# Performance work log

Hardware: AMD Instinct MI355X
Metric: run time of the kernel (lower is better)

The kernel has to match this reference:

```python
import jax, jax.numpy as jnp
from jax import lax

D_MODEL = 2048
BATCH = 32
SEQ = 256
DEPTH = 4
DEC_BATCH = 2
DEC_SEQ = 1024
PAST_LEN = 512

GRID_W = 64
A_GROUPS = 8
A_GROUP_DIM = 128
A_WIDTH = A_GROUPS * A_GROUP_DIM
A_CHUNK = 128
B_HEADS = 8
B_HEAD_DIM = 128
B_WIDTH = B_HEADS * B_HEAD_DIM
NB_ROWS_MAX = 8
NB_COLS = 16
ROPE_THETA = 10000.0
CTX_Q_BLOCK = 128
C_HEADS = 8
C_KEY_DIM = 128
C_VAL_DIM = 128
C_FWIDTH = C_HEADS * C_KEY_DIM
C_VWIDTH = C_HEADS * C_VAL_DIM
C_CHUNK = 32
D_FF = -(-8 * D_MODEL // (3 * 256)) * 256
NORM_EPS = 1e-6
NEG_INF = -1e30
IN_SIZES = (A_WIDTH, A_WIDTH, B_WIDTH, B_WIDTH, B_WIDTH, C_FWIDTH, C_FWIDTH, C_FWIDTH,
            C_VWIDTH, C_VWIDTH, D_MODEL, D_MODEL, D_MODEL)
IN_WIDTH = sum(IN_SIZES)


def rmsnorm(x, g=None):
    xf = x.astype(jnp.float32)
    y = xf * lax.rsqrt(jnp.mean(xf * xf, -1, keepdims=True) + NORM_EPS)
    if g is not None:
        y = y * g.astype(jnp.float32)
    return y.astype(x.dtype)


def layernorm_plain(x):
    xf = x.astype(jnp.float32)
    mu = jnp.mean(xf, -1, keepdims=True)
    var = jnp.mean(jnp.square(xf - mu), -1, keepdims=True)
    return ((xf - mu) * lax.rsqrt(var + NORM_EPS)).astype(x.dtype)


def split_cols(z):
    out, start = [], 0
    for size in IN_SIZES:
        out.append(z[..., start:start + size])
        start += size
    return out


def ada_mod(cond, w_ada_l, b_ada_l):
    m = jax.nn.silu(cond) @ w_ada_l + b_ada_l
    return jnp.split(m[:, None, :], 6, axis=-1)


def axial_rope(x):
    n, hd = x.shape[1], x.shape[-1]
    ax = hd // 2
    pos = jnp.arange(n)
    inv = ROPE_THETA ** (-jnp.arange(0, ax, 2, dtype=jnp.float32) / ax)

    def rot(xa, p):
        ang = p.astype(jnp.float32)[:, None] * inv[None, :]
        ang = jnp.concatenate([ang, ang], -1)[None, :, None, :]
        x1, x2 = jnp.split(xa, 2, axis=-1)
        return xa * jnp.cos(ang) + jnp.concatenate([-x2, x1], -1) * jnp.sin(ang)

    xf = x.astype(jnp.float32)
    out = jnp.concatenate([rot(xf[..., :ax], pos // GRID_W), rot(xf[..., ax:], pos % GRID_W)], -1)
    return out.astype(x.dtype)


def chunk_mlp(u, v, w_s, b_s):
    bsz, n, _ = u.shape
    u = jax.nn.gelu(u)
    v = layernorm_plain(jax.nn.gelu(v))
    vr = v.reshape(bsz, n // A_CHUNK, A_CHUNK, A_GROUPS, A_GROUP_DIM)
    z = jnp.einsum('gts,bnsgc->bntgc', w_s, vr) + b_s.T[:, :, None]
    return u * z.reshape(bsz, n, A_WIDTH)


def ctx_attention(q, k, v):
    bsz, n, h, hd = q.shape
    scale = hd ** -0.5
    qb = q.reshape(bsz, n // CTX_Q_BLOCK, CTX_Q_BLOCK, h, hd).swapaxes(0, 1)

    def block(q_blk):
        s = jnp.einsum('bqhd,blhd->bhql', q_blk, k).astype(jnp.float32) * scale
        p = jax.nn.softmax(s, axis=-1).astype(v.dtype)
        return jnp.einsum('bhql,blhd->bqhd', p, v)

    return lax.map(block, qb).swapaxes(0, 1).reshape(bsz, n, h, hd)


def nbhd_attention(q, k, v, k_ctx, v_ctx, rpb):
    bsz, n, h, hd = q.shape
    rows = n // GRID_W
    wr = min(NB_ROWS_MAX, rows)
    scale = hd ** -0.5
    grid = lambda t: t.reshape(bsz, rows, GRID_W, h, hd)
    qg, kg, vg = grid(q), grid(k), grid(v)
    cols = jnp.arange(GRID_W)
    c_start = jnp.clip(cols - NB_COLS // 2, 0, GRID_W - NB_COLS)
    col_ok = (cols[None, :] >= c_start[:, None]) & (cols[None, :] < c_start[:, None] + NB_COLS)
    dc_idx = jnp.clip(cols[None, :] - cols[:, None] + NB_COLS - 1, 0, 2 * NB_COLS - 2)
    rpb_cols = rpb[:, :, dc_idx]
    n_loc = wr * GRID_W

    def row_block(r):
        r_start = jnp.clip(r - wr // 2, 0, rows - wr)
        q_r = lax.dynamic_index_in_dim(qg, r, axis=1, keepdims=False)
        k_r = lax.dynamic_slice_in_dim(kg, r_start, wr, axis=1)
        v_r = lax.dynamic_slice_in_dim(vg, r_start, wr, axis=1)
        dr_idx = r_start + jnp.arange(wr) - r + NB_ROWS_MAX - 1
        bias = jnp.take(rpb_cols, dr_idx, axis=1).transpose(0, 2, 1, 3).astype(jnp.float32)
        s_loc = jnp.einsum('bqhd,bjkhd->bhqjk', q_r, k_r).astype(jnp.float32) * scale + bias[None]
        s_loc = jnp.where(col_ok[:, None, :], s_loc, NEG_INF)
        s_ctx = jnp.einsum('bqhd,blhd->bhql', q_r, k_ctx).astype(jnp.float32) * scale
        s = jnp.concatenate([s_loc.reshape(bsz, h, GRID_W, n_loc), s_ctx], -1)
        p = jax.nn.softmax(s, axis=-1).astype(v.dtype)
        p_loc = p[..., :n_loc].reshape(bsz, h, GRID_W, wr, GRID_W)
        return (jnp.einsum('bhqjk,bjkhd->bqhd', p_loc, v_r)
                + jnp.einsum('bhql,blhd->bqhd', p[..., n_loc:], v_ctx))

    o = lax.map(row_block, jnp.arange(rows))
    return o.swapaxes(0, 1).reshape(bsz, n, h, hd)


def hgrn_lower_bounds(lb_logits):
    p = jax.nn.softmax(lb_logits.astype(jnp.float32), axis=1)
    cs = jnp.cumsum(p, axis=1)
    return cs - cs[:, :1]


def hgrn_gates(z, lb):
    zf = z.astype(jnp.float32)
    log_f = jnp.logaddexp(jnp.log(lb), jnp.log1p(-lb) + jax.nn.log_sigmoid(zf))
    k = (1.0 - lb) * jax.nn.sigmoid(-zf)
    return log_f, k


def hgrn_scan(q, k, v, log_f, s0):
    bsz, n, h, _ = q.shape
    dv = v.shape[-1]
    nch = n // C_CHUNK

    def chunks(t):
        return t.astype(jnp.float32).reshape(bsz, nch, C_CHUNK, h, t.shape[-1]).swapaxes(0, 1)

    causal = jnp.tril(jnp.ones((C_CHUNK, C_CHUNK), dtype=bool))[None, :, :, None, None]

    def step(state, xs):
        qc, kc, vc, lf = xs
        b = jnp.cumsum(lf, axis=1)
        o_inter = jnp.einsum('bthd,bhde->bthe', qc * jnp.exp(b), state)
        decay = jnp.exp(jnp.where(causal, b[:, :, None] - b[:, None, :], -jnp.inf))
        attn = jnp.einsum('bthd,bshd,btshd->bhts', qc, kc, decay)
        o_intra = jnp.einsum('bhts,bshe->bthe', attn, vc)
        b_last = b[:, -1]
        state = (jnp.exp(b_last)[..., None] * state
                 + jnp.einsum('bshd,bshe->bhde', kc * jnp.exp(b_last[:, None] - b), vc))
        return state, o_inter + o_intra

    s_fin, o = lax.scan(step, s0.astype(jnp.float32), (chunks(q), chunks(k), chunks(v), chunks(log_f)))
    return o.swapaxes(0, 1).reshape(bsz, n, h, dv), s_fin


def hgrn_bidir(q, k_f, k_b, log_f_f, log_f_b, v, s0_f, s0_b):
    o_f, s_f = hgrn_scan(q, k_f, v, log_f_f, s0_f)
    rev = lambda t: jnp.flip(t, axis=1)
    o_b, s_b = hgrn_scan(rev(q), rev(k_b), rev(v), rev(log_f_b), s0_b)
    return o_f + rev(o_b), s_f, s_b


def swiglu(h, w_i, w_o):
    up, gate = jnp.split(h @ w_i, 2, axis=-1)
    return (jax.nn.silu(gate) * up) @ w_o


def trunk_layer(x, cond, p, lb, l, ctx):
    bsz, n, _ = x.shape
    sh1, sc1, g1, sh2, sc2, g2 = ada_mod(cond, p['w_ada'][l], p['b_ada'][l])
    gains = p['norm_g'][l]
    h = rmsnorm(x, gains[0]) * (1.0 + sc1) + sh1
    (a_u, a_v, b_q, b_k, b_v, c_q, c_ff, c_fb, c_i, c_g,
     gt_a, gt_b, gt_c) = split_cols(h @ p['w_in'][l])
    y_a = chunk_mlp(a_u, a_v, p['a_w'][l], p['a_b'][l])
    heads = lambda t: t.reshape(bsz, n, B_HEADS, B_HEAD_DIM)
    q, k, v = heads(b_q), heads(b_k), heads(b_v)
    if ctx is None:
        o_b = ctx_attention(q, k, v)
        s0_f = jnp.zeros((bsz, C_HEADS, C_KEY_DIM, C_VAL_DIM), jnp.float32)
        s0_b = s0_f
    else:
        k_ctx, v_ctx, s0_f, s0_b = ctx
        o_b = nbhd_attention(axial_rope(q), axial_rope(k), v, k_ctx, v_ctx, p['rpb'][l])
    y_b = o_b.reshape(bsz, n, B_WIDTH)
    chead = lambda t, d: t.reshape(bsz, n, C_HEADS, d)
    log_f_f, k_f = hgrn_gates(c_ff, lb[0, l])
    log_f_b, k_b = hgrn_gates(c_fb, lb[1, l])
    o_c, s_f, s_b = hgrn_bidir(chead(jax.nn.silu(c_q), C_KEY_DIM), chead(k_f, C_KEY_DIM), chead(k_b, C_KEY_DIM),
                               chead(log_f_f, C_KEY_DIM), chead(log_f_b, C_KEY_DIM), chead(c_i, C_VAL_DIM),
                               s0_f, s0_b)
    y_c = rmsnorm(o_c).reshape(bsz, n, C_VWIDTH).astype(x.dtype) * jax.nn.silu(c_g)
    merged = (jax.nn.sigmoid(gt_a) * (y_a @ p['w_up_a'][l])
              + jax.nn.sigmoid(gt_b) * (y_b @ p['w_up_b'][l])
              + jax.nn.sigmoid(gt_c) * (y_c @ p['w_up_c'][l]))
    x = x + g1 * rmsnorm(merged @ p['w_out'][l], gains[1])
    h2 = rmsnorm(x, gains[2]) * (1.0 + sc2) + sh2
    x = x + g2 * rmsnorm(swiglu(h2, p['w_ffn_in'][l], p['w_ffn_out'][l]), gains[3])
    if ctx is None:
        return x, (k, v, jnp.stack([s_f, s_b], axis=1))
    return x, None


def setup_inputs(seed: int = 0) -> dict:
    key = jax.random.key(seed)
    ks = jax.random.split(key, 22)
    nrm = lambda kk, shape, s: jax.random.normal(kk, shape, jnp.float32) * s
    return {
        'x_prompt': nrm(ks[0], (BATCH, SEQ, D_MODEL), 1.0),
        'x_sample': nrm(ks[1], (DEC_BATCH, DEC_SEQ, D_MODEL), 1.0),
        'cache_attn_k': nrm(ks[2], (DEC_BATCH, DEPTH, PAST_LEN, B_HEADS, B_HEAD_DIM), 1.0),
        'cache_attn_v': nrm(ks[3], (DEC_BATCH, DEPTH, PAST_LEN, B_HEADS, B_HEAD_DIM), 1.0),
# ... rest of the reference not shown
```

## Files before the change

### kernel.hip

```cpp
#include <hip/hip_runtime.h>
#include <cstdio>
#include <cstdint>
namespace pg8 {
#define PG8_LAS __attribute__((address_space(3)))
typedef unsigned short bf16_t;
typedef short bf16x8 __attribute__((ext_vector_type(8)));
typedef float f32x4 __attribute__((ext_vector_type(4)));
typedef unsigned u32x4 __attribute__((ext_vector_type(4)));
constexpr int BM = 256, BK = 64, HALF = 128, HTB = HALF * BK * 2  , STAGE_BYTES = 8 * HTB, NXCD = 8, WGM = 8;

__host__ __device__ __forceinline__ int lds_byte(int r, int c) { const int st = (r >> 4) * 2 + (c >> 5), rr = r & 15, cc = c & 31, ob = rr * 64 + cc * 2; return st * 1024 + (ob ^ (((ob >> 9) & 1) << 5)); }
__host__ __device__ __forceinline__ void stage_rc(int b, int& R, int& C) { const int st = b / 1024, sb = b % 1024, swz = sb ^ (((sb >> 9) & 1) << 5); R = (st >> 1) * 16 + swz / 64; C = (st & 1) * 32 + (swz % 64) / 2; }
__host__ __device__ __forceinline__ int perm32(int rho) { const int n = rho >> 4, i = rho & 15; return 8 * (i >> 2) + 4 * n + (i & 3); }

struct Unit { int pm, pn, kq; };
struct SplitOrder {
    int G, c;
    __host__ __device__ void init(int G_, int c_) { G = G_; c = c_; }
    __host__ __device__ bool next(int i, Unit& u) const { const long L = (long)i * G + c; if (L >= 256) return false; const int t = (int)L >> 2; u.kq = (int)L & 3; u.pm = t & 7; u.pn = t >> 3; return true; }
    __device__ __forceinline__ void a_ready(const Unit&) const {}
    __device__ __forceinline__ void done(const Unit&) const {}
};
struct Gemm { const bf16_t* A; const bf16_t* Bt; int M, N, K, lda, ldb, koff; };

// ... 208 lines not shown
__device__ __forceinline__ unsigned xb_add(unsigned* p, unsigned v) { return __hip_atomic_fetch_add(p, v, __ATOMIC_RELAXED, __HIP_MEMORY_SCOPE_AGENT); }
__device__ __forceinline__ unsigned xb_xcc_id() { return (unsigned)__builtin_amdgcn_s_getreg((3 << 11) | 20) & 0xFu; }
#define XB_SPIN(cond, bar) do { unsigned _sp = 0; while (cond) { __builtin_amdgcn_s_sleep(1); \
    if ((++_sp & 255u) == 0u) { if (xb_ld(&(bar)[XB_TMO])) break; if (_sp > XB_SPIN_CAP) { atomicAdd(&(bar)[XB_TMO], 1u); break; } } } } while (0)
struct XcdBarrier { unsigned* bar; unsigned x; volatile LAS unsigned* st; };
__device__ __forceinline__ XcdBarrier xcd_barrier_post(unsigned* bar, volatile LAS unsigned* st) {
    XcdBarrier b; b.bar = bar; b.x = xb_xcc_id(); b.st = st;
    if (threadIdx.x == 0) (void)xb_add(&bar[XB_XCNT(b.x)], 1u);
    return b;
}
__device__ __forceinline__ void xcd_barrier_complete(unsigned* bar, unsigned x, unsigned& nloc, unsigned& nx) {
    const unsigned G = gridDim.x * gridDim.y * gridDim.z;
    unsigned sum, cnt, mine, sp = 0u;
    for (;;) {
        sum = 0u; cnt = 0u; mine = 0u;
#pragma unroll
        for (unsigned j = 0; j < 16; ++j) { const unsigned c = xb_ld(&bar[XB_XCNT(j)]); sum += c; cnt += (c > 0u) ? 1u : 0u; mine = (j == x) ? c : mine; }
        if (sum == G) break;
        __builtin_amdgcn_s_sleep(1);
        if ((++sp & 255u) == 0u) { if (xb_ld(&bar[XB_TMO])) break; if (sp > XB_SPIN_CAP) { atomicAdd(&bar[XB_TMO], 1u); break; } }
    }
    nloc = mine > 0u ? mine : 1u; nx = cnt > 0u ? cnt : 1u;
}
__device__ __forceinline__ void xcd_barrier(const XcdBarrier& b) {
    asm volatile("s_waitcnt vmcnt(0)" ::: "memory");
    __syncthreads();
    if (threadIdx.x == 0) {
        unsigned* bar = b.bar;
        __builtin_amdgcn_s_waitcnt(0);
        unsigned nloc = b.st[0], nx = b.st[1];
        if (nloc == 0u) { xcd_barrier_complete(bar, b.x, nloc, nx); b.st[0] = nloc; b.st[1] = nx; }
        const unsigned old = xb_add(&bar[XB_XSUB(b.x)], 1u);
        const unsigned gen = old / nloc;
        if (old + 1u == (gen + 1u) * nloc) {
            __builtin_amdgcn_fence(__ATOMIC_RELEASE, "agent");
            asm volatile("s_waitcnt vmcnt(0)" ::: "memory");
            const unsigned og = xb_add(&bar[XB_TOP], 1u);
            const unsigned tg = og / nx;
            if (og + 1u == (tg + 1u) * nx) xb_add(&bar[XB_TOPGEN], 1u);
            else XB_SPIN(xb_ld(&bar[XB_TOPGEN]) == tg, bar);
            __builtin_amdgcn_fence(__ATOMIC_ACQUIRE, "agent");
            xb_add(&bar[XB_XGEN(b.x)], 1u);
            asm volatile("s_waitcnt vmcnt(0)" ::: "memory");
        } else {
            XB_SPIN(xb_ld(&bar[XB_XGEN(b.x)]) == gen, bar);
            __builtin_amdgcn_fence(__ATOMIC_ACQUIRE, "agent");
            asm volatile("s_waitcnt vmcnt(0)" ::: "memory");
        }
    }
    __syncthreads();
}

struct EpiIn {
    static constexpr bool PERM = true, AFTER_DRAIN = false, HOOK = false; static constexpr int H1 = -1, H2 = -1;
    bf16* Z; float* LOGF; const float* lbp  ; float* outK; float* outV;
    template <int KIND>
    __device__ __forceinline__ void body(const f32x4 (&acc)[2][2][4][2], const pg8::Unit& u, int wr, int wc, int fr, int fq) const {
        const int row0 = u.pm * 256 + wr * 64 + fr, colt = u.pn * 256 + wc * 32 + 8 * fq;
        const int seg = u.pn >> 2;
#pragma unroll
        for (int ai = 0; ai < 2; ++ai)
#pragma unroll
            for (int m = 0; m < 4; ++m) {
                const int row = row0 + ai * 128 + m * 16;
                bf16* zrow = Z + (size_t)row * INW + colt;
#pragma unroll
                for (int bj = 0; bj < 2; ++bj) {
                    float v[8];
#pragma unroll
                    for (int j = 0; j < 4; ++j) { v[j] = acc[ai][bj][m][0][j]; v[4 + j] = acc[ai][bj][m][1][j]; }
                    if (KIND == 5) {
                        const int c2 = colt + bj * 128 - 6144;
                        const float* lb = lbp + (seg - 6) * 4096 + (c2 & 1023);
                        float o[8];
#pragma unroll
                        for (int j = 0; j < 8; ++j) { const float b = lb[j]; o[j] = logf(b + (1.0f - b) * sigmoidf_(v[j])); }
                        float* dst = LOGF + (size_t)row * 2048 + c2;
                        *(f32x4*)dst = (f32x4){o[0], o[1], o[2], o[3]}; *(f32x4*)(dst + 4) = (f32x4){o[4], o[5], o[6], o[7]};
                    } else {
                        if (KIND == 4) {
                            if (row < NCTX) { float* dst = (seg == 3 ? outK : outV) + ((size_t)(row >> 8) * 1024 + (row & 255)) * 1024 + (colt + bj * 128 - (seg == 3 ? 3072 : 4096));
                                *(f32x4*)dst = (f32x4){v[0], v[1], v[2], v[3]}; *(f32x4*)(dst + 4) = (f32x4){v[4], v[5], v[6], v[7]}; }
                        }
                        if (KIND == 1) {
#pragma unroll
                            for (int j = 0; j < 8; ++j) v[j] = gelu_tanh_(v[j]);
                        }
                        if (KIND == 2) {
#pragma unroll
                            for (int j = 0; j < 8; ++j) v[j] = siluf_(v[j]);
                        }
                        if (KIND == 3) {
#pragma unroll
                            for (int j = 0; j < 8; ++j) v[j] = sigmoidf_(v[j]);
                        }
                        *(v4u*)(zrow + bj * 128) = pack8(v);
                    }
                }
                asm volatile("" ::: "memory");
            }
    }
    __device__ __forceinline__ void operator()(const f32x4 (&acc)[2][2][4][2], const pg8::Unit& u, int wr, int wc, int fr, int fq) const {
        const int seg = u.pn >> 2;
        if (seg >= 10) body<3>(acc, u, wr, wc, fr, fq);
        else if (seg == 0 || seg == 1) body<1>(acc, u, wr, wc, fr, fq);
        else if (seg == 5 || seg == 9) body<2>(acc, u, wr, wc, fr, fq);
        else if (seg == 3 || seg == 4) body<4>(acc, u, wr, wc, fr, fq);
        else if (seg == 6 || seg == 7) body<5>(acc, u, wr, wc, fr, fq);
        else body<0>(acc, u, wr, wc, fr, fq);
    }
};
struct EpiUpK {
    static constexpr bool PERM = true, AFTER_DRAIN = false, HOOK = true; static constexpr int H1 = 16, H2 = 32;
    const bf16* Zg  ; bf16* MG;
    __device__ __forceinline__ void hook(f32x4 (&acc)[2][2][4][2], const pg8::Unit& u, int t, int wr, int wc, int fr, int fq) const {
        int frl = fr, fql = fq; asm volatile("" : "+v"(frl), "+v"(fql));
        const int row0 = u.pm * 256 + wr * 64 + frl, colt = u.pn * 256 + wc * 32 + 8 * fql;
        const bf16* zn = Zg + (t == 16 ? 0 : 2048);
#pragma unroll
        for (int ai = 0; ai < 2; ++ai) {
            v4u nw[4][2], dw[4][2];
#pragma unroll
            for (int m = 0; m < 4; ++m)
#pragma unroll
                for (int bj = 0; bj < 2; ++bj) { const size_t ro = (size_t)(row0 + ai * 128 + m * 16) * INW + colt + bj * 128; nw[m][bj] = *(const v4u*)(zn + ro); dw[m][bj] = *(const v4u*)(zn + 2048 + ro); }
#pragma unroll
            for (int m = 0; m < 4; ++m)
#pragma unroll
                for (int bj = 0; bj < 2; ++bj) {
                    float gn[8], gd[8]; unpack8(nw[m][bj], gn); unpack8(dw[m][bj], gd);
#pragma unroll
                    for (int j = 0; j < 4; ++j) { acc[ai][bj][m][0][j] *= gn[j] * __builtin_amdgcn_rcpf(gd[j]); acc[ai][bj][m][1][j] *= gn[4 + j] * __builtin_amdgcn_rcpf(gd[4 + j]); }
                }
            asm volatile("" ::: "memory");
        }
    }
    __device__ __forceinline__ void operator()(const f32x4 (&acc)[2][2][4][2], const pg8::Unit& u, int wr, int wc, int fr, int fq) const {
        const int row0 = u.pm * 256 + wr * 64 + fr, colt = u.pn * 256 + wc * 32 + 8 * fq;
#pragma unroll
        for (int ai = 0; ai < 2; ++ai)
#pragma unroll
            for (int m = 0; m < 4; ++m) {
                const int row = row0 + ai * 128 + m * 16;
#pragma unroll
                for (int bj = 0; bj < 2; ++bj) {
                    const int col = colt + bj * 128;
                    float g[8]; unpack8(*(const v4u*)(Zg + 4096 + (size_t)row * INW + col), g);
                    float v[8];
#pragma unroll
                    for (int j = 0; j < 4; ++j) { v[j] = acc[ai][bj][m][0][j] * g[j]; v[4 + j] = acc[ai][bj][m][1][j] * g[4 + j]; }
                    *(v4u*)(MG + (size_t)row * DM + col) = pack8(v);
                }
                asm volatile("" ::: "memory");
            }
    }
};
struct EpiBf16P {
    static constexpr bool PERM = true, AFTER_DRAIN = false, HOOK = false; static constexpr int H1 = -1, H2 = -1;
    bf16* C; int ldc; size_t kq_stride;
    __device__ __forceinline__ void operator()(const f32x4 (&acc)[2][2][4][2], const pg8::Unit& u, int wr, int wc, int fr, int fq) const {
        const int row0 = u.pm * 256 + wr * 64 + fr, colt = u.pn * 256 + wc * 32 + 8 * fq;
#pragma unroll
        for (int ai = 0; ai < 2; ++ai)
#pragma unroll
            for (int m = 0; m < 4; ++m) {
                bf16* rp = C + (size_t)u.kq * kq_stride + (size_t)(row0 + ai * 128 + m * 16) * ldc + colt;
#pragma unroll
                for (int bj = 0; bj < 2; ++bj) { float v[8];
#pragma unroll
                    for (int j = 0; j < 4; ++j) { v[j] = acc[ai][bj][m][0][j]; v[4 + j] = acc[ai][bj][m][1][j]; }
                    *(v4u*)(rp + bj * 128) = pack8(v); }
            }
    }
};
struct EpiSwi {
    static constexpr bool PERM = true, AFTER_DRAIN = false, HOOK = false; static constexpr int H1 = -1, H2 = -1;
    bf16* ACT;
    __device__ __forceinline__ void operator()(const f32x4 (&acc)[2][2][4][2], const pg8::Unit& u, int wr, int wc, int fr, int fq) const {
        const int row0 = u.pm * 256 + wr * 64 + fr, colt = u.pn * 128 + wc * 32 + 8 * fq;
#pragma unroll
        for (int ai = 0; ai < 2; ++ai)
#pragma unroll
            for (int m = 0; m < 4; ++m) {
                float v[8];
#pragma unroll
                for (int j = 0; j < 4; ++j) { v[j] = siluf_(acc[ai][1][m][0][j]) * acc[ai][0][m][0][j]; v[4 + j] = siluf_(acc[ai][1][m][1][j]) * acc[ai][0][m][1][j]; }
                *(v4u*)(ACT + (size_t)(row0 + ai * 128 + m * 16) * DFF + colt) = pack8(v);
            }
    }
};

struct Ctx {
    LAS unsigned char* lds; int tid, lane, wave, vcu, G;
};

__device__ __forceinline__ void cvt_item(const float* W, int N, int k0, int n0, bf16* dst, int dld, int drow0, int dcol0, LAS float* scr, int lane) {
    const float* src = W + (size_t)(k0 + (lane >> 4)) * N + n0 + 4 * (lane & 15);
    f32x4 v[16];
#pragma unroll
    for (int i = 0; i < 16; ++i) v[i] = *(const f32x4*)(src + (size_t)(4 * i) * N);
#pragma unroll
    for (int i = 0; i < 16; ++i) { LAS float* s = scr + (4 * i + (lane >> 4)) * 65 + 4 * (lane & 15); s[0] = v[i].x; s[1] = v[i].y; s[2] = v[i].z; s[3] = v[i].w; }
    asm volatile("s_waitcnt lgkmcnt(0)" ::: "memory");
    const int c = lane & 7;
#pragma unroll
    for (int j = 0; j < 8; ++j) { const int n = (lane >> 3) + 8 * j; const LAS float* s = scr + (8 * c) * 65 + n;
        v4u o; o.x = pk2(s[0 * 65], s[1 * 65]); o.y = pk2(s[2 * 65], s[3 * 65]); o.z = pk2(s[4 * 65], s[5 * 65]); o.w = pk2(s[6 * 65], s[7 * 65]);
        *(v4u*)(dst + (size_t)(drow0 + n) * dld + dcol0 + 8 * c) = o; }
    asm volatile("s_waitcnt lgkmcnt(0)" ::: "memory");
}
constexpr int IT_IN = 32 * 256, IT_UP = 16 * 32, IT_OUT = 32 * 32, IT_FI = 32 * 176, IT_FO = 88 * 32, IT_LAYER = IT_IN + 3 * IT_UP + IT_OUT + IT_FI + IT_FO;
__device__ __forceinline__ void cvt_layer_item(const Args& a, int l, int r, LAS float* scr, int lane) {
    bf16* wl = (bf16*)(a.ws + WS_WT) + (size_t)l * WL_ELEMS;
    if (r < IT_IN) { const int kb = r / 256, nb = r % 256; cvt_item(a.w_in + (size_t)l * DM * INW, INW, 64 * kb, 64 * nb, wl + OFF_IN, DM, 64 * nb, 64 * kb, scr, lane); return; }
    r -= IT_IN;
    if (r < 3 * IT_UP) { const int br = r / IT_UP, q = r % IT_UP, kb = q / 32, nb = q % 32;
        const float* w = (br == 0 ? a.w_up_a : (br == 1 ? a.w_up_b : a.w_up_c)) + (size_t)l * 1024 * DM;
        cvt_item(w, DM, 64 * kb, 64 * nb, wl + OFF_UP, YW, 64 * nb, 1024 * br + 64 * kb, scr, lane); return; }
    r -= 3 * IT_UP;
    if (r < IT_OUT) { const int kb = r / 32, nb = r % 32; cvt_item(a.w_out + (size_t)l * DM * DM, DM, 64 * kb, 64 * nb, wl + OFF_OUT, DM, 64 * nb, 64 * kb, scr, lane); return; }
    r -= IT_OUT;
    if (r < IT_FI) { const int kb = r / 176, nb = r % 176; const int n0 = 64 * nb;
        const int drow = (n0 < DFF) ? (256 * (n0 / 128) + (n0 % 128)) : (256 * ((n0 - DFF) / 128) + 128 + ((n0 - DFF) % 128));
        cvt_item(a.w_fi + (size_t)l * DM * NFI, NFI, 64 * kb, n0, wl + OFF_FI, DM, drow, 64 * kb, scr, lane); return; }
    r -= IT_FI;
    { const int kb = r / 32, nb = r % 32; cvt_item(a.w_fo + (size_t)l * DFF * DM, DM, 64 * kb, 64 * nb, wl + OFF_FO, DFF, 64 * nb, 64 * kb, scr, lane); }
}
__device__ __forceinline__ void phase_prologue(const Args& a, const Ctx& F) {
    unsigned char* ws = a.ws;
// ... 360 lines not shown
        const LAS unsigned char* vp = F.lds + AV_OFF + (8 * h + q4) * VP + 2 * (32 * ct0 + 16 * gq) + 8 * p4;
#pragma unroll
        for (int ks = 0; ks < 8; ++ks) {
            const bf16x8 wb = *(const LAS bf16x8*)(wp + 32 * ks);
#pragma unroll
            for (int c2 = 0; c2 < 2; ++c2) {
                const LAS unsigned char* v0 = vp + 16 * ks * VP + 64 * c2;
                acc[c2] = MFMA32(tr_pair(v0, v0 + 4 * VP), wb, acc[c2]);
            }
        }
    }
    {
        const int t = 32 * ttile + r; const float bsv = a.a_b[(l * 8 + g) * 128 + t];
        const bf16* up = Z + (size_t)(m0 + t) * INW + 128 * g + 4 * h; bf16* yp = Y + (size_t)(m0 + t) * YW + 128 * g + 4 * h;
#pragma unroll
        for (int c2 = 0; c2 < 2; ++c2)
#pragma unroll
            for (int g4 = 0; g4 < 4; ++g4) {
                const int c = 32 * (ct0 + c2) + 8 * g4;
                const v2u uw = *(const v2u*)(up + c);
                v2u o; o.x = cvtpk(bf2f_lo(uw.x) * (acc[c2][4 * g4] + bsv), bf2f_hi(uw.x) * (acc[c2][4 * g4 + 1] + bsv));
                o.y = cvtpk(bf2f_lo(uw.y) * (acc[c2][4 * g4 + 2] + bsv), bf2f_hi(uw.y) * (acc[c2][4 * g4 + 3] + bsv));
                *(v2u*)(yp + c) = o;
            }
    }
    __syncthreads();
}

constexpr int HP = 272;
constexpr int HG_QD = 0, HG_KD = 32 * HP, HG_KL = 2 * 32 * HP, HG_V = 3 * 32 * HP, HG_G = 4 * 32 * HP, HG_BUF = HG_G + 512, HG_DIR = 2 * HG_BUF;
struct HgPre { v4u q[2], v[2]; f32x4 f[4]; };
__device__ __forceinline__ void hg_load(HgPre& P, const bf16* Z, const float* LOGF, size_t m, int dir, int hd, int d0) {
    const bf16* zr = Z + m * INW + hd * 128 + d0; const float* fr = LOGF + m * 2048 + dir * 1024 + hd * 128 + d0;
    P.q[0] = *(const v4u*)(zr + 5120); P.q[1] = *(const v4u*)(zr + 5128); P.v[0] = *(const v4u*)(zr + 8192); P.v[1] = *(const v4u*)(zr + 8200);
#pragma unroll
    for (int j = 0; j < 4; ++j) P.f[j] = *(const f32x4*)(fr + 4 * j);
}
template <int CTRL, int ROWMASK> __device__ __forceinline__ float dpp_add(float x) {
    return x + __int_as_float(__builtin_amdgcn_update_dpp(0, __float_as_int(x), CTRL, ROWMASK, 0xF, true)); }
__device__ __forceinline__ float scan32(float x) {
    x = dpp_add<0x111, 0xF>(x); x = dpp_add<0x112, 0xF>(x); x = dpp_add<0x114, 0xF>(x); x = dpp_add<0x118, 0xF>(x); x = dpp_add<0x142, 0xA>(x); return x; }
__device__ __forceinline__ void hg_estep(const HgPre& P, LAS unsigned char* buf, int lane_, int w4) {
    int lane = lane_; asm volatile("" : "+v"(lane));
    const int tt = lane & 31, hf = lane >> 5, d0 = 32 * w4 + 16 * hf;
    float bl[16];
#pragma unroll
    for (int j = 0; j < 16; ++j) bl[j] = scan32(P.f[j >> 2][j & 3]);
    LAS unsigned char* row = buf + tt * HP + 2 * d0;
#pragma unroll
    for (int hh = 0; hh < 2; ++hh) {
        float qd[8], kd[8], kl[8];
        float q[8]; unpack8(P.q[hh], q);
#pragma unroll
        for (int j = 0; j < 8; ++j) { const int jj = 8 * hh + j; const float bC0 = __int_as_float(__builtin_amdgcn_readlane(__float_as_int(bl[jj]), 31)), bC1 = __int_as_float(__builtin_amdgcn_readlane(__float_as_int(bl[jj]), 63)); const float bC = hf ? bC1 : bC0; const float k = 1.0f - __expf(P.f[jj >> 2][jj & 3]);
            qd[j] = q[j] * __expf(bl[jj]); kd[j] = k * __expf(fminf(-bl[jj], 80.0f)); kl[j] = k * __expf(bC - bl[jj]); }
        *(LAS v4u*)(row + HG_QD + 16 * hh) = pack8(qd); *(LAS v4u*)(row + HG_KD + 16 * hh) = pack8(kd); *(LAS v4u*)(row + HG_KL + 16 * hh) = pack8(kl);
        asm volatile("" ::: "memory");
    }
    *(LAS v4u*)(row + HG_V) = P.v[0]; *(LAS v4u*)(row + HG_V + 16) = P.v[1];
    if (tt == 31) {
#pragma unroll
        for (int j4 = 0; j4 < 4; ++j4) *(LAS f32x4*)(buf + HG_G + 4 * (d0 + 4 * j4)) = (f32x4){__expf(bl[4 * j4]), __expf(bl[4 * j4 + 1]), __expf(bl[4 * j4 + 2]), __expf(bl[4 * j4 + 3])};
    }
}
__device__ __forceinline__ void hg_mstep(f32x16 (&S)[4], const LAS unsigned char* buf, int lane_, int w4, float* Og, int c, int n, int dir, int mbase, int hd) {
    int lane = lane_; asm volatile("" : "+v"(lane));
    const int r = lane & 31, h = lane >> 5, g = (lane >> 4) & 1, q4 = (lane & 15) >> 2, p4 = lane & 3;
    f32x16 X0;
#pragma unroll
    for (int i = 0; i < 16; ++i) X0[i] = 0.f;
    {   const LAS unsigned char* kp = buf + HG_KD + r * HP + 16 * h; const LAS unsigned char* qp = buf + HG_QD + r * HP + 16 * h;
#pragma unroll
        for (int ks = 0; ks < 8; ++ks) X0 = MFMA32(*(const LAS bf16x8*)(kp + 32 * ks), *(const LAS bf16x8*)(qp + 32 * ks), X0); }
    f32x16 O0;
#pragma unroll
    for (int i = 0; i < 16; ++i) O0[i] = 0.f;
    {
        const LAS unsigned char* qp = buf + HG_QD + r * HP + 8 * h;
#pragma unroll
        for (int dt = 0; dt < 4; ++dt)
#pragma unroll
            for (int st = 0; st < 2; ++st) {
                const s16x4 lo = *(const LAS s16x4*)(qp + 2 * (32 * dt + 16 * st)), hi = *(const LAS s16x4*)(qp + 2 * (32 * dt + 16 * st + 8));
                O0 = MFMA32(__builtin_shufflevector(lo, hi, 0, 1, 2, 3, 4, 5, 6, 7), pack_regs(S[dt], st), O0);
            }
    }
#pragma unroll
    for (int i = 0; i < 16; ++i) { const int srow = (i & 3) + 8 * (i >> 2) + 4 * h; X0[i] = (srow <= r) ? X0[i] : 0.f; }
    {
        const LAS unsigned char* vp = buf + HG_V + (4 * h + q4) * HP + 2 * (32 * w4 + 16 * g) + 8 * p4;
        O0 = MFMA32(pack_regs(X0, 0), tr_pair(vp, vp + 8 * HP), O0);
        O0 = MFMA32(pack_regs(X0, 1), tr_pair(vp + 16 * HP, vp + 24 * HP), O0);
    }
    asm volatile("" ::: "memory");
    {
        const LAS float* G = (const LAS float*)(buf + HG_G);
        const LAS unsigned char* vp = buf + HG_V + (8 * h + q4) * HP + 2 * (32 * w4 + 16 * g) + 8 * p4;
        const bf16x8 vb0 = tr_pair(vp, vp + 4 * HP), vb1 = tr_pair(vp + 16 * HP, vp + 20 * HP);
#pragma unroll
        for (int dt = 0; dt < 4; ++dt) {
#pragma unroll
            for (int g4 = 0; g4 < 4; ++g4) { const f32x4 gv = *(const LAS f32x4*)(G + 32 * dt + 8 * g4 + 4 * h);
#pragma unroll
                for (int jj = 0; jj < 4; ++jj) S[dt][4 * g4 + jj] *= gv[jj]; }
            const LAS unsigned char* kp = buf + HG_KL + (8 * h + q4) * HP + 2 * (32 * dt + 16 * g) + 8 * p4;
            S[dt] = MFMA32(tr_pair(kp, kp + 4 * HP), vb0, S[dt]);
            S[dt] = MFMA32(tr_pair(kp + 16 * HP, kp + 20 * HP), vb1, S[dt]);
                }
    }
    {
        const int tb = 32 * c + 4 * h; const int p0 = dir ? (n - 1 - tb) : tb, stp = dir ? -1024 : 1024;
        float* ob = Og + (size_t)mbase * 1024 + hd * 128 + 32 * w4;
        const int o0 = p0 * 1024 + r;
#pragma unroll
        for (int i = 0; i < 16; ++i) ob[o0 + ((i & 3) + 8 * (i >> 2)) * stp] = O0[i];
    }
}
__device__ __forceinline__ void unitHgrn(const Args& a, const Ctx& F, int l, bool lat, int b, int hd) {
    const bf16* Z = (const bf16*)(a.ws + WS_Z); const float* LOGF = (const float*)(a.ws + WS_LOGF); bf16* Y = (bf16*)(a.ws + WS_Y);
    const int w4 = F.wave & 3, lane = F.lane;
    LAS unsigned char* base = F.lds;
    const int n = lat ? 1024 : 256, mbase = lat ? NCTX + b * 1024 : b * 256, nch = n >> 5, ng = 2 * nch;
    __syncthreads();
    if (F.wave < 4) {
        const int tt = lane & 31, d0 = 32 * w4 + 16 * (lane >> 5);
        HgPre P;
        hg_load(P, Z, LOGF, (size_t)(mbase + tt), 0, hd, d0);
        hg_estep(P, base, lane, w4);
        {   const int g1 = 1, dir1 = (g1 >= nch), c1 = g1 - dir1 * nch, p1 = 32 * c1 + tt; hg_load(P, Z, LOGF, (size_t)(mbase + (dir1 ? (n - 1 - p1) : p1)), dir1, hd, d0); }
        asm volatile("s_waitcnt lgkmcnt(0)" ::: "memory"); __builtin_amdgcn_s_barrier(); asm volatile("" ::: "memory");
#pragma unroll 1
        for (int g = 0; g < ng; ++g) {
            if (g + 1 < ng) {
                hg_estep(P, base + ((g + 1) & 1) * HG_BUF, lane, w4);
                if (g + 2 < ng) { const int g2 = g + 2, dir2 = (g2 >= nch), c2 = g2 - dir2 * nch, p2 = 32 * c2 + tt; hg_load(P, Z, LOGF, (size_t)(mbase + (dir2 ? (n - 1 - p2) : p2)), dir2, hd, d0); }
            }
            asm volatile("s_waitcnt lgkmcnt(0)" ::: "memory"); __builtin_amdgcn_s_barrier(); asm volatile("" ::: "memory");
        }
    } else {
        const int r = lane & 31, h = lane >> 5, h512 = 512 * h;
        f32x16 S[4];
        if (lat) {
            const float* sp = a.state + ((((size_t)b * 4 + l) * 2 + 0) * 8 + hd) * 16384 + 32 * w4 + r;
#pragma unroll
            for (int dt = 0; dt < 4; ++dt)
#pragma unroll
                for (int i = 0; i < 16; ++i) S[dt][i] = sp[(32 * dt + (i & 3) + 8 * (i >> 2)) * 128 + h512];
        } else {
#pragma unroll
            for (int dt = 0; dt < 4; ++dt)
#pragma unroll
                for (int i = 0; i < 16; ++i) S[dt][i] = 0.f;
        }
        asm volatile("s_waitcnt lgkmcnt(0)" ::: "memory"); __builtin_amdgcn_s_barrier(); asm volatile("" ::: "memory");
#pragma unroll 1
        for (int g = 0; g < ng; ++g) {
            const int dir = (g >= nch), c = g - dir * nch;
            if (g == nch) {
                if (!lat) {
                    float* so = a.out + OUT_S + ((((size_t)b * 4 + l) * 2 + 0) * 8 + hd) * 16384 + 32 * w4 + r;
#pragma unroll
                    for (int dt = 0; dt < 4; ++dt)
#pragma unroll
                        for (int i = 0; i < 16; ++i) { so[(32 * dt + (i & 3) + 8 * (i >> 2)) * 128 + h512] = S[dt][i]; S[dt][i] = 0.f; }
                } else {
                    const float* sp = a.state + ((((size_t)b * 4 + l) * 2 + 1) * 8 + hd) * 16384 + 32 * w4 + r;
#pragma unroll
                    for (int dt = 0; dt < 4; ++dt)
#pragma unroll
                        for (int i = 0; i < 16; ++i) S[dt][i] = sp[(32 * dt + (i & 3) + 8 * (i >> 2)) * 128 + h512];
                }
            }
            hg_mstep(S, base + (g & 1) * HG_BUF, lane, w4, (float*)(a.ws + (dir ? WS_OB : WS_OF)), c, n, dir, mbase, hd);
            asm volatile("s_waitcnt lgkmcnt(0)" ::: "memory"); __builtin_amdgcn_s_barrier(); asm volatile("" ::: "memory");
        }
        if (!lat) {
            float* so = a.out + OUT_S + ((((size_t)b * 4 + l) * 2 + 1) * 8 + hd) * 16384 + 32 * w4 + r;
#pragma unroll
            for (int dt = 0; dt < 4; ++dt)
#pragma unroll
                for (int i = 0; i < 16; ++i) so[(32 * dt + (i & 3) + 8 * (i >> 2)) * 128 + h512] = S[dt][i];
        }
    }
    __syncthreads();
    {
        const float* OFp = (const float*)(a.ws + WS_OF); const float* OBp = (const float*)(a.ws + WS_OB);
        const int e16 = 16 * (F.tid & 7);
        for (int t0 = 0; t0 < n; t0 += 64) {
            const size_t m = (size_t)(mbase + t0 + (F.tid >> 3));
            float o[16]; float ss = 0.f;
#pragma unroll
            for (int j = 0; j < 4; ++j) { const f32x4 p = *((const f32x4*)(OFp + m * 1024 + hd * 128 + e16) + j), qv = *((const f32x4*)(OBp + m * 1024 + hd * 128 + e16) + j);
                const f32x4 sv = p + qv; o[4 * j] = sv.x; o[4 * j + 1] = sv.y; o[4 * j + 2] = sv.z; o[4 * j + 3] = sv.w; ss += (sv.x * sv.x + sv.y * sv.y) + (sv.z * sv.z + sv.w * sv.w); }
            ss += __shfl_xor(ss, 1); ss += __shfl_xor(ss, 2); ss += __shfl_xor(ss, 4);
            const float rn = 1.0f / sqrtf(ss * (1.0f / 128.0f) + EPS);
            float g0[8], g1[8];
            unpack8(*(const v4u*)(Z + m * INW + 9216 + hd * 128 + e16), g0); unpack8(*(const v4u*)(Z + m * INW + 9216 + hd * 128 + e16 + 8), g1);
            float y0[8], y1[8];
#pragma unroll
            for (int j = 0; j < 8; ++j) { y0[j] = o[j] * rn * g0[j]; y1[j] = o[8 + j] * rn * g1[j]; }
            *(v4u*)(Y + m * YW + 2048 + hd * 128 + e16) = pack8(y0); *(v4u*)(Y + m * YW + 2048 + hd * 128 + e16 + 8) = pack8(y1);
        }
    }
    __syncthreads();
}

__device__ __forceinline__ const Args* args_ptr() { unsigned long long p = (unsigned long long)__builtin_amdgcn_kernarg_segment_ptr(); asm volatile("" : "+s"(p)); return (const Args*)(const void __attribute__((address_space(4)))*)p; }
__device__ __forceinline__ Ctx make_ctx() {
    Ctx F; int t = threadIdx.x; asm volatile("" : "+v"(t));
    unsigned z = 0; asm volatile("" : "+s"(z));
    F.lds = (LAS unsigned char*)(uintptr_t)z;
    F.tid = t; F.lane = t & 63; F.wave = __builtin_amdgcn_readfirstlane(t >> 6);
    F.G = gridDim.x; { const int bx = blockIdx.x; F.vcu = (F.G % 8 == 0) ? (bx % 8) * (F.G / 8) + bx / 8 : bx; }
    return F;
}
constexpr int NU_CV = 400, NU_HL = 16, NU_AL = 256, NU_HC = 256, NU_AC = 256, NU_A = 640, NU_M1 = NU_HL + NU_AL + NU_HC + NU_AC + NU_A;
#ifndef PROBE_UT
#define PROBE_UT (-1)
#endif
__device__ __forceinline__ void phase_mixers(int l, int qslot) {
    for (;;) {
        int u;
        {   const Args& a = *args_ptr(); const Ctx F = make_ctx();
            unsigned* head = (unsigned*)(a.ws + WS_CTL) + CW_Q + 64 * qslot;
            volatile LAS unsigned* bc = (volatile LAS unsigned*)(F.lds + LDSCTL_OFF) + 4;
            __syncthreads();
            if (F.tid == 0) bc[0] = __hip_atomic_fetch_add(head, 1u, __ATOMIC_RELAXED, __HIP_MEMORY_SCOPE_AGENT);
            __syncthreads();
            u = (int)bc[0]; }
        u = __builtin_amdgcn_readfirstlane(u);
        if (u >= NU_M1) {
            const int cu = u - NU_M1;
            if (l >= DEPTH - 1 || cu >= NU_CV) break;
            const Args& a = *args_ptr(); const Ctx F = make_ctx();
            LAS float* scr = (LAS float*)(F.lds + F.wave * 16640);
            for (int k = 0; k < 6; ++k) cvt_layer_item(a, l + 1, cu * 48 + k * 8 + F.wave, scr, F.lane);
            continue;
        }
        if (u < NU_HL) { for (int rr = 0; rr < (PROBE_UT == 0 ? 2 : 1); ++rr) { const Args& a = *args_ptr(); const Ctx F = make_ctx(); unitHgrn(a, F, l, true, u >> 3, u & 7); } continue; }
        u -= NU_HL;
        if (u < NU_AL) { for (int rr = 0; rr < (PROBE_UT == 1 ? 2 : 1); ++rr) { const Args& a = *args_ptr(); const Ctx F = make_ctx(); unitAttnLat(a, F, l, u); } continue; }
        u -= NU_AL;
        if (u < NU_HC) { for (int rr = 0; rr < (PROBE_UT == 2 ? 2 : 1); ++rr) { const Args& a = *args_ptr(); const Ctx F = make_ctx(); unitHgrn(a, F, l, false, u >> 3, u & 7); } continue; }
        u -= NU_HC;
        if (u < NU_AC) { for (int rr = 0; rr < (PROBE_UT == 3 ? 2 : 1); ++rr) { const Args& a = *args_ptr(); const Ctx F = make_ctx(); unitAttnCtx(a, F, u); } continue; }
        u -= NU_AC;
        for (int rr = 0; rr < (PROBE_UT == 4 ? 2 : 1); ++rr) { const Args& a = *args_ptr(); const Ctx F = make_ctx(); unitA(a, F, l, u); }
    }
}

__global__ void __launch_bounds__(NTHR, 2) fwd(Args a_in) {
    extern __shared__ __attribute__((aligned(16))) unsigned char lds_raw[];
    volatile LAS unsigned* MISC = (volatile LAS unsigned*)((LAS unsigned char*)lds_raw + LDSCTL_OFF);
    for (int u = threadIdx.x; u < 256; u += NTHR) MISC[u] = 0u;
    __syncthreads();
    const int lo = a_in.ph_lo, hi = a_in.ph_hi;
    const bool multi = (hi - lo) > 1;
    XcdBarrier bar; bar.bar = (unsigned*)(a_in.ws + WS_CTL) + CW_BAR; bar.x = 0; bar.st = MISC;
    if (multi) bar = xcd_barrier_post((unsigned*)(a_in.ws + WS_CTL) + CW_BAR, MISC);
#ifndef PMASK
#define PMASK 0xFFFFFFFFu
#endif
#define PM(b) ((PMASK >> (b)) & 1u)
#define IN(k) (lo <= (k) && (k) < hi)
#define SEAM(k) do { if (IN(k) && IN((k) + 1)) xcd_barrier(bar); } while (0)
#ifndef PROBE_P
#define PROBE_P (-1)
#define PROBE_N 0
#define PROBE_L 1
#endif
#define REP_BEGIN(k) for (int rep = 0; rep < ((PROBE_P == (k) && l == PROBE_L) ? 1 + PROBE_N : 1); ++rep) {
#define REP_END(k) if (PROBE_P == (k) && l == PROBE_L && rep < PROBE_N) xcd_barrier(bar); }

    if (PM(0) && IN(PH_PRO)) { const int l = PROBE_L; REP_BEGIN(0) const Args& a = *args_ptr(); const Ctx F = make_ctx(); phase_prologue(a, F); REP_END(0) SEAM(PH_PRO); }
    if (PM(1) && IN(PH_T1)) { const int l = PROBE_L; REP_BEGIN(1) const Args& a = *args_ptr(); const Ctx F = make_ctx(); const float* MOD = (const float*)(a.ws + WS_MOD);
        rownorm_phase(a, F, true, nullptr, nullptr, nullptr, true, a.norm_g + 0, MOD + 1 * 2048, MOD + 0 * 2048); REP_END(1) SEAM(PH_T1); }

    for (int l = 0; l < DEPTH; ++l) {
        const int pb = PH_L0 + l * PH_PER_LAYER;
        if (PM(2) && IN(pb + 0)) { REP_BEGIN(2)
            const Args& a = *args_ptr(); const Ctx F = make_ctx(); unsigned char* ws = a.ws; const bf16* wl = (const bf16*)(ws + WS_WT) + (size_t)l * WL_ELEMS;
            pg8::Gemm g{(const bf16*)(ws + WS_H), wl + OFF_IN, MTOK, INW, DM, DM, DM, 0}; pg8::StaticOrder S; S.init(MTOK, INW, F.G, (int)blockIdx.x);
            EpiIn E{(bf16*)(ws + WS_Z), (float*)(ws + WS_LOGF), (const float*)(ws + WS_LB) + l * 1024, a.out + OUT_K + (size_t)l * 262144, a.out + OUT_V + (size_t)l * 262144};
            pg8::gemm_phase<EpiIn, pg8::StaticOrder, true, true>(F.lds, g, S, E);
            REP_END(2) SEAM(pb + 0);
        }
        if (PM(3) && IN(pb + 1)) { REP_BEGIN(3) phase_mixers(l, l + 4 * rep); REP_END(3) SEAM(pb + 1); }
        if (PM(5) && IN(pb + 3)) { REP_BEGIN(5)
            const Args& a = *args_ptr(); const Ctx F = make_ctx(); unsigned char* ws = a.ws; const bf16* wl = (const bf16*)(ws + WS_WT) + (size_t)l * WL_ELEMS;
            pg8::StaticOrder S; S.init(MTOK, DM, F.G, (int)blockIdx.x);
            pg8::Gemm g{(const bf16*)(ws + WS_Y), wl + OFF_UP, MTOK, DM, YW, YW, YW, 0}; EpiUpK E{(const bf16*)(ws + WS_Z) + 10240, (bf16*)(ws + WS_MG)};
            pg8::gemm_phase<EpiUpK, pg8::StaticOrder, true, true>(F.lds, g, S, E);
            REP_END(5) SEAM(pb + 3);
// ... 70 lines not shown
```

Before: 7.655 ms.

## Interleave next-layer weight conversion with mixer units and use exp2 in HGRN

The mixer work queue no longer appends next-layer weight conversion items after all mixer units. It interleaves them, one conversion item (half the previous size) after every two mixer units, so conversion overlaps the compute-bound mixers instead of forming a tail. The HGRN decay logs are now stored in base 2 (scaled by log2(e)) so the scan can use the hardware exp2 instruction, with the clamp adjusted to match. HGRN preprocessing now runs on the even waves rather than the first four. NST constants are added to the epilogue structs but appear unused.

```diff
diff --git a/kernel.hip b/kernel.hip
--- a/kernel.hip
+++ b/kernel.hip
@@ -284,7 +284,7 @@
 }
 
 struct EpiIn {
-    static constexpr bool PERM = true, AFTER_DRAIN = false, HOOK = false; static constexpr int H1 = -1, H2 = -1;
+    static constexpr bool PERM = true, AFTER_DRAIN = false, HOOK = false; static constexpr int H1 = -1, H2 = -1, NST = 16;
     bf16* Z; float* LOGF; const float* lbp  ; float* outK; float* outV;
     template <int KIND>
     __device__ __forceinline__ void body(const f32x4 (&acc)[2][2][4][2], const pg8::Unit& u, int wr, int wc, int fr, int fq) const {
@@ -306,7 +306,7 @@
                         const float* lb = lbp + (seg - 6) * 4096 + (c2 & 1023);
                         float o[8];
 #pragma unroll
-                        for (int j = 0; j < 8; ++j) { const float b = lb[j]; o[j] = logf(b + (1.0f - b) * sigmoidf_(v[j])); }
+                        for (int j = 0; j < 8; ++j) { const float b = lb[j]; o[j] = 1.4426950408889634f * logf(b + (1.0f - b) * sigmoidf_(v[j])); }
                         float* dst = LOGF + (size_t)row * 2048 + c2;
                         *(f32x4*)dst = (f32x4){o[0], o[1], o[2], o[3]}; *(f32x4*)(dst + 4) = (f32x4){o[4], o[5], o[6], o[7]};
                     } else {
@@ -343,7 +343,7 @@
     }
 };
 struct EpiUpK {
-    static constexpr bool PERM = true, AFTER_DRAIN = false, HOOK = true; static constexpr int H1 = 16, H2 = 32;
+    static constexpr bool PERM = true, AFTER_DRAIN = false, HOOK = true; static constexpr int H1 = 16, H2 = 32, NST = 16;
     const bf16* Zg  ; bf16* MG;
     __device__ __forceinline__ void hook(f32x4 (&acc)[2][2][4][2], const pg8::Unit& u, int t, int wr, int wc, int fr, int fq) const {
         int frl = fr, fql = fq; asm volatile("" : "+v"(frl), "+v"(fql));
@@ -388,7 +388,7 @@
     }
 };
 struct EpiBf16P {
-    static constexpr bool PERM = true, AFTER_DRAIN = false, HOOK = false; static constexpr int H1 = -1, H2 = -1;
+    static constexpr bool PERM = true, AFTER_DRAIN = false, HOOK = false; static constexpr int H1 = -1, H2 = -1, NST = 16;
     bf16* C; int ldc; size_t kq_stride;
     __device__ __forceinline__ void operator()(const f32x4 (&acc)[2][2][4][2], const pg8::Unit& u, int wr, int wc, int fr, int fq) const {
         const int row0 = u.pm * 256 + wr * 64 + fr, colt = u.pn * 256 + wc * 32 + 8 * fq;
@@ -406,7 +406,7 @@
     }
 };
 struct EpiSwi {
-    static constexpr bool PERM = true, AFTER_DRAIN = false, HOOK = false; static constexpr int H1 = -1, H2 = -1;
+    static constexpr bool PERM = true, AFTER_DRAIN = false, HOOK = false; static constexpr int H1 = -1, H2 = -1, NST = 16;
     bf16* ACT;
     __device__ __forceinline__ void operator()(const f32x4 (&acc)[2][2][4][2], const pg8::Unit& u, int wr, int wc, int fr, int fq) const {
         const int row0 = u.pm * 256 + wr * 64 + fr, colt = u.pn * 128 + wc * 32 + 8 * fq;
@@ -873,15 +873,15 @@
         float qd[8], kd[8], kl[8];
         float q[8]; unpack8(P.q[hh], q);
 #pragma unroll
-        for (int j = 0; j < 8; ++j) { const int jj = 8 * hh + j; const float bC0 = __int_as_float(__builtin_amdgcn_readlane(__float_as_int(bl[jj]), 31)), bC1 = __int_as_float(__builtin_amdgcn_readlane(__float_as_int(bl[jj]), 63)); const float bC = hf ? bC1 : bC0; const float k = 1.0f - __expf(P.f[jj >> 2][jj & 3]);
-            qd[j] = q[j] * __expf(bl[jj]); kd[j] = k * __expf(fminf(-bl[jj], 80.0f)); kl[j] = k * __expf(bC - bl[jj]); }
+        for (int j = 0; j < 8; ++j) { const int jj = 8 * hh + j; const float bC0 = __int_as_float(__builtin_amdgcn_readlane(__float_as_int(bl[jj]), 31)), bC1 = __int_as_float(__builtin_amdgcn_readlane(__float_as_int(bl[jj]), 63)); const float bC = hf ? bC1 : bC0; const float k = 1.0f - __builtin_amdgcn_exp2f(P.f[jj >> 2][jj & 3]);
+            qd[j] = q[j] * __builtin_amdgcn_exp2f(bl[jj]); kd[j] = k * __builtin_amdgcn_exp2f(fminf(-bl[jj], 115.0f)); kl[j] = k * __builtin_amdgcn_exp2f(bC - bl[jj]); }
         *(LAS v4u*)(row + HG_QD + 16 * hh) = pack8(qd); *(LAS v4u*)(row + HG_KD + 16 * hh) = pack8(kd); *(LAS v4u*)(row + HG_KL + 16 * hh) = pack8(kl);
         asm volatile("" ::: "memory");
     }
     *(LAS v4u*)(row + HG_V) = P.v[0]; *(LAS v4u*)(row + HG_V + 16) = P.v[1];
     if (tt == 31) {
 #pragma unroll
-        for (int j4 = 0; j4 < 4; ++j4) *(LAS f32x4*)(buf + HG_G + 4 * (d0 + 4 * j4)) = (f32x4){__expf(bl[4 * j4]), __expf(bl[4 * j4 + 1]), __expf(bl[4 * j4 + 2]), __expf(bl[4 * j4 + 3])};
+        for (int j4 = 0; j4 < 4; ++j4) *(LAS f32x4*)(buf + HG_G + 4 * (d0 + 4 * j4)) = (f32x4){__builtin_amdgcn_exp2f(bl[4 * j4]), __builtin_amdgcn_exp2f(bl[4 * j4 + 1]), __builtin_amdgcn_exp2f(bl[4 * j4 + 2]), __builtin_amdgcn_exp2f(bl[4 * j4 + 3])};
     }
 }
 __device__ __forceinline__ void hg_mstep(f32x16 (&S)[4], const LAS unsigned char* buf, int lane_, int w4, float* Og, int c, int n, int dir, int mbase, int hd) {
@@ -939,11 +939,11 @@
 }
 __device__ __forceinline__ void unitHgrn(const Args& a, const Ctx& F, int l, bool lat, int b, int hd) {
     const bf16* Z = (const bf16*)(a.ws + WS_Z); const float* LOGF = (const float*)(a.ws + WS_LOGF); bf16* Y = (bf16*)(a.ws + WS_Y);
-    const int w4 = F.wave & 3, lane = F.lane;
+    const int w4 = F.wave >> 1, lane = F.lane;
     LAS unsigned char* base = F.lds;
     const int n = lat ? 1024 : 256, mbase = lat ? NCTX + b * 1024 : b * 256, nch = n >> 5, ng = 2 * nch;
     __syncthreads();
-    if (F.wave < 4) {
+    if ((F.wave & 1) == 0) {
         const int tt = lane & 31, d0 = 32 * w4 + 16 * (lane >> 5);
         HgPre P;
         hg_load(P, Z, LOGF, (size_t)(mbase + tt), 0, hd, d0);
@@ -1035,7 +1035,7 @@
     F.G = gridDim.x; { const int bx = blockIdx.x; F.vcu = (F.G % 8 == 0) ? (bx % 8) * (F.G / 8) + bx / 8 : bx; }
     return F;
 }
-constexpr int NU_CV = 400, NU_HL = 16, NU_AL = 256, NU_HC = 256, NU_AC = 256, NU_A = 640, NU_M1 = NU_HL + NU_AL + NU_HC + NU_AC + NU_A;
+constexpr int NU_CV = 800, NU_HL = 16, NU_AL = 256, NU_HC = 256, NU_AC = 256, NU_A = 640, NU_M1 = NU_HL + NU_AL + NU_HC + NU_AC + NU_A;
 #ifndef PROBE_UT
 #define PROBE_UT (-1)
 #endif
@@ -1050,16 +1050,20 @@
             __syncthreads();
             u = (int)bc[0]; }
         u = __builtin_amdgcn_readfirstlane(u);
-        if (u >= NU_M1) {
-            const int cu = u - NU_M1;
-            if (l >= DEPTH - 1 || cu >= NU_CV) break;
-            const Args& a = *args_ptr(); const Ctx F = make_ctx();
-            LAS float* scr = (LAS float*)(F.lds + F.wave * 16640);
-            for (int k = 0; k < 6; ++k) cvt_layer_item(a, l + 1, cu * 48 + k * 8 + F.wave, scr, F.lane);
-            continue;
-        }
         if (u < NU_HL) { for (int rr = 0; rr < (PROBE_UT == 0 ? 2 : 1); ++rr) { const Args& a = *args_ptr(); const Ctx F = make_ctx(); unitHgrn(a, F, l, true, u >> 3, u & 7); } continue; }
         u -= NU_HL;
+        if (l < DEPTH - 1) {
+            if (u >= 3 * NU_CV) break;
+            const int trip = u / 3, pos = u - 3 * trip;
+            if (pos == 2) {
+                const Args& a = *args_ptr(); const Ctx F = make_ctx();
+                LAS float* scr = (LAS float*)(F.lds + F.wave * 16640);
+                for (int k = 0; k < 3; ++k) cvt_layer_item(a, l + 1, trip * 24 + k * 8 + F.wave, scr, F.lane);
+                continue;
+            }
+            u = 2 * trip + pos;
+            if (u >= NU_M1 - NU_HL) continue;
+        } else if (u >= NU_M1 - NU_HL) break;
         if (u < NU_AL) { for (int rr = 0; rr < (PROBE_UT == 1 ? 2 : 1); ++rr) { const Args& a = *args_ptr(); const Ctx F = make_ctx(); unitAttnLat(a, F, l, u); } continue; }
         u -= NU_AL;
         if (u < NU_HC) { for (int rr = 0; rr < (PROBE_UT == 2 ? 2 : 1); ++rr) { const Args& a = *args_ptr(); const Ctx F = make_ctx(); unitHgrn(a, F, l, false, u >> 3, u & 7); } continue; }
```

Result: no change. 7.556 ms (-1.3%).
